# Kernel optimization log

Measured on AMD Instinct MI355X. Metric: run time of the kernel, lower is better.

## Reference

```python
"""Hybrid decoder layer (Hymba-style parallel head groups) over all positions at once.

Each layer:
  u = RMSNorm(h)
  one combined input projection of u -> columns partitioned into
    mLSTM group (4 heads): q, k (short causal conv + SiLU), v, output gate o, input gate i, forget gate f
    dilated sliding-window attention group (8 heads): q, k, v (QK-norm + rotary)
  mLSTM: chunkwise-parallel matrix memory with exponential input gate, sigmoid forget gate, max stabiliser
  attention: every head evaluates the three causal dilated patterns (128,1),(512,4),(2048,16);
             the three outputs are combined per position weighted by their softmax denominators
  concat(mLSTM heads, attention heads) -> one output projection -> residual
  u2 = RMSNorm(h); SwiGLU FFN -> residual

Inputs: x (BATCH, SEQ, D_MODEL) float32 plus per-layer parameters stacked over DEPTH.
Output: (BATCH, SEQ, D_MODEL).
"""
import jax
import jax.numpy as jnp
from jax import lax
import numpy as np

D_MODEL = 2048
BATCH = 2
SEQ = 4096
DEPTH = 1

M_HEADS = 4
A_HEADS = 8
M_V_DIM = D_MODEL // 2 // M_HEADS
M_QK_DIM = M_V_DIM // 2
A_HEAD_DIM = D_MODEL // 2 // A_HEADS
M_CHUNK = 64
CONV_WIDTH = 4
GATE_CAP = 15.0
ATTN_PATTERNS = ((128, 1), (512, 4), (2048, 16))
ROPE_THETA = 10000.0
NORM_EPS = 1e-6
D_FF = ((8 * D_MODEL + 3 * 256 - 1) // (3 * 256)) * 256
M_QK_WIDTH = M_HEADS * M_QK_DIM
M_V_WIDTH = M_HEADS * M_V_DIM
A_WIDTH = A_HEADS * A_HEAD_DIM
MIX_WIDTH = M_V_WIDTH + A_WIDTH
SPLIT_SIZES = (M_QK_WIDTH, M_QK_WIDTH, M_V_WIDTH, M_V_WIDTH, M_HEADS, M_HEADS, A_WIDTH, A_WIDTH, A_WIDTH)
IN_WIDTH = 2 * M_QK_WIDTH + 2 * M_V_WIDTH + 2 * M_HEADS + 3 * A_WIDTH


def rms_norm(x, w):
    xf = x.astype(jnp.float32)
    y = xf * lax.rsqrt(jnp.mean(xf * xf, axis=-1, keepdims=True) + NORM_EPS)
    return y * w.astype(jnp.float32)


def to_heads(t, n_heads):
    b, s, _ = t.shape
    return t.reshape(b, s, n_heads, -1).transpose(0, 2, 1, 3)


def from_heads(t):
    b, h, s, d = t.shape
    return t.transpose(0, 2, 1, 3).reshape(b, s, h * d)


def soft_cap(z):
    return GATE_CAP * jnp.tanh(z / GATE_CAP)


def causal_short_conv(x, w, b):
    k_width = w.shape[0]
    s = x.shape[1]
    xp = jnp.pad(x, ((0, 0), (k_width - 1, 0), (0, 0)))
    y = b
    for j in range(k_width):
        y = y + w[j] * xp[:, j:j + s]
    return y


def rope_tables(s, dim):
    inv_freq = ROPE_THETA ** (-jnp.arange(0, dim, 2, dtype=jnp.float32) / dim)
    ang = jnp.arange(s, dtype=jnp.float32)[:, None] * inv_freq[None, :]
    return jnp.cos(ang), jnp.sin(ang)


def apply_rope(x, cos, sin):
    half = x.shape[-1] // 2
    x1, x2 = x[..., :half], x[..., half:]
    return jnp.concatenate([x1 * cos - x2 * sin, x2 * cos + x1 * sin], axis=-1)


def mlstm_chunkwise(q, k, v, i_pre, f_pre):
    """q,k (B,H,S,Dk), v (B,H,S,Dv), i_pre/f_pre (B,H,S) -> h (B,H,S,Dv), all float32."""
    b, h, s, dk = q.shape
    dv = v.shape[-1]
    L = M_CHUNK
    nc = s // L
    q = q.reshape(b, h, nc, L, dk) * (dk ** -0.5)
    k = k.reshape(b, h, nc, L, dk)
    v = v.reshape(b, h, nc, L, dv)
    log_i = i_pre.reshape(b, h, nc, L)
    log_f = jax.nn.log_sigmoid(f_pre).reshape(b, h, nc, L)
    cum_f = jnp.cumsum(log_f, axis=-1)
    g = cum_f[..., -1]
    a = g[..., None] - cum_f + log_i
    m_loc = jnp.max(a, axis=-1)
    w_state = jnp.exp(a - m_loc[..., None])
    kv_c = jnp.einsum('bhcl,bhcld,bhcle->bhcde', w_state, k, v)
    n_c = jnp.einsum('bhcl,bhcld->bhcd', w_state, k)

    def step(carry, inp):
        c_st, n_st, m_st = carry
        kv, nn, ml, gg = inp
        m_new = jnp.maximum(gg + m_st, ml)
        s_old = jnp.exp(gg + m_st - m_new)
        s_new = jnp.exp(ml - m_new)
        c_new = s_old[..., None, None] * c_st + s_new[..., None, None] * kv
        n_new = s_old[..., None] * n_st + s_new[..., None] * nn
        return (c_new, n_new, m_new), (c_st, n_st, m_st)

    init = (jnp.zeros((b, h, dk, dv), jnp.float32), jnp.zeros((b, h, dk), jnp.float32),
            jnp.zeros((b, h), jnp.float32))
    xs = (jnp.moveaxis(kv_c, 2, 0), jnp.moveaxis(n_c, 2, 0), jnp.moveaxis(m_loc, 2, 0), jnp.moveaxis(g, 2, 0))
    _, (c_prev, n_prev, m_prev) = lax.scan(step, init, xs)
    c_prev = jnp.moveaxis(c_prev, 0, 2)
    n_prev = jnp.moveaxis(n_prev, 0, 2)
    m_prev = jnp.moveaxis(m_prev, 0, 2)

    causal = jnp.tril(jnp.ones((L, L), dtype=bool))
    d_log = cum_f[..., :, None] - cum_f[..., None, :] + log_i[..., None, :]
    d_log = jnp.where(causal, d_log, -jnp.inf)
    inter_log = cum_f + m_prev[..., None]
    m_t = jnp.maximum(inter_log, jnp.max(d_log, axis=-1))
    p_intra = jnp.exp(d_log - m_t[..., None])
    w_inter = jnp.exp(inter_log - m_t)
    s_qk = jnp.einsum('bhctd,bhcsd->bhcts', q, k) * p_intra
    num = (w_inter[..., None] * jnp.einsum('bhctd,bhcde->bhcte', q, c_prev)
           + jnp.einsum('bhcts,bhcse->bhcte', s_qk, v))
    den = w_inter * jnp.einsum('bhctd,bhcd->bhct', q, n_prev) + jnp.sum(s_qk, axis=-1)
    out = num / jnp.maximum(jnp.abs(den), jnp.exp(-m_t))[..., None]
    return out.reshape(b, h, s, dv)


def dilated_window_attention(q, k, v, window, dilation):
    """Causal: query t attends to t, t-d, ..., t-window. q,k,v (B,H,S,Dh) float32.
    Returns output (B,H,S,Dh) and log softmax denominator (B,H,S)."""
    b, h, s, dh = q.shape
    w_sub = window // dilation
    L = s // dilation
    nb = -(-L // w_sub)
    lp = nb * w_sub

    def to_sub(t):
        t = t.reshape(b, h, L, dilation, dh).transpose(0, 1, 3, 2, 4)
        return jnp.pad(t, ((0, 0), (0, 0), (0, 0), (0, lp - L), (0, 0)))

    def band(t):
        t = jnp.pad(t, ((0, 0), (0, 0), (0, 0), (w_sub, 0), (0, 0))).reshape(b, h, dilation, nb + 1, w_sub, dh)
        return jnp.concatenate([t[:, :, :, :-1], t[:, :, :, 1:]], axis=4)

    qb = to_sub(q).reshape(b, h, dilation, nb, w_sub, dh)
    kb = band(to_sub(k))
    vb = band(to_sub(v))
    scores = jnp.einsum('bhrnqd,bhrnkd->bhrnqk', qb, kb) * (dh ** -0.5)
    qi = jnp.arange(w_sub)[:, None]
    kj = jnp.arange(2 * w_sub)[None, :]
    blk = jnp.arange(nb)[:, None, None]
    dist = qi + w_sub - kj
    valid = (dist >= 0) & (dist <= w_sub) & (blk * w_sub + kj - w_sub >= 0)
    scores = jnp.where(valid, scores, -jnp.inf)
    m = jnp.max(scores, axis=-1, keepdims=True)
    p = jnp.exp(scores - m)
    den = jnp.sum(p, axis=-1)
    o = jnp.einsum('bhrnqk,bhrnkd->bhrnqd', p, vb) / den[..., None]
    lse = m[..., 0] + jnp.log(den)
    o = o.reshape(b, h, dilation, lp, dh)[:, :, :, :L].transpose(0, 1, 3, 2, 4).reshape(b, h, s, dh)
    lse = lse.reshape(b, h, dilation, lp)[:, :, :, :L].transpose(0, 1, 3, 2).reshape(b, h, s)
    return o, lse


def setup_inputs(seed: int = 0) -> dict:
    key = jax.random.key(seed)
    ks = jax.random.split(key, 20)
    f32 = jnp.float32

    def nrm(k, shape, scale):
        return jax.random.normal(k, shape, f32) * scale

    return {
        "x": nrm(ks[0], (BATCH, SEQ, D_MODEL), 1.0),
        "norm1_w": 1.0 + nrm(ks[1], (DEPTH, D_MODEL), 0.02),
        "w_in": nrm(ks[2], (DEPTH, D_MODEL, IN_WIDTH), D_MODEL ** -0.5),
        "conv_w": nrm(ks[3], (DEPTH, CONV_WIDTH, 2 * M_QK_WIDTH), CONV_WIDTH ** -0.5),
        "conv_b": nrm(ks[4], (DEPTH, 2 * M_QK_WIDTH), 0.01),
        "igate_b": nrm(ks[5], (DEPTH, M_HEADS), 0.1),
        "fgate_b": jnp.linspace(3.0, 6.0, M_HEADS, dtype=f32) + nrm(ks[6], (DEPTH, M_HEADS), 0.1),
        "q_norm_w": 1.0 + nrm(ks[7], (DEPTH, A_HEAD_DIM), 0.02),
        "k_norm_w": 1.0 + nrm(ks[8], (DEPTH, A_HEAD_DIM), 0.02),
        "mlstm_norm_w": 1.0 + nrm(ks[9], (DEPTH, M_HEADS, M_V_DIM), 0.02),
        "attn_norm_w": 1.0 + nrm(ks[10], (DEPTH, A_HEADS, A_HEAD_DIM), 0.02),
        "w_out": nrm(ks[11], (DEPTH, MIX_WIDTH, D_MODEL), MIX_WIDTH ** -0.5),
        "norm2_w": 1.0 + nrm(ks[12], (DEPTH, D_MODEL), 0.02),
        "w_gate": nrm(ks[13], (DEPTH, D_MODEL, D_FF), D_MODEL ** -0.5),
        "w_up": nrm(ks[14], (DEPTH, D_MODEL, D_FF), D_MODEL ** -0.5),
        "w_down": nrm(ks[15], (DEPTH, D_FF, D_MODEL), D_FF ** -0.5),
    }


def reference(x, norm1_w, w_in, conv_w, conv_b, igate_b, fgate_b, q_norm_w, k_norm_w,
              mlstm_norm_w, attn_norm_w, w_out, norm2_w, w_gate, w_up, w_down):
    dtype = x.dtype
    s = x.shape[1]
    cos, sin = rope_tables(s, A_HEAD_DIM)
    split_points = np.cumsum(SPLIT_SIZES)[:-1].tolist()
    h = x
    for l in range(DEPTH):
        u = rms_norm(h, norm1_w[l]).astype(dtype)
        proj = jnp.matmul(u, w_in[l]).astype(jnp.float32)
        mq, mk, mv, mo, mi, mf, aq, ak, av = jnp.split(proj, split_points, axis=-1)

        qk = jax.nn.silu(causal_short_conv(jnp.concatenate([mq, mk], axis=-1),
                                           conv_w[l].astype(jnp.float32), conv_b[l].astype(jnp.float32)))
        mq, mk = qk[..., :M_QK_WIDTH], qk[..., M_QK_WIDTH:]
        i_pre = soft_cap(mi + igate_b[l].astype(jnp.float32)).transpose(0, 2, 1)
        f_pre = soft_cap(mf + fgate_b[l].astype(jnp.float32)).transpose(0, 2, 1)
        hm = mlstm_chunkwise(to_heads(mq, M_HEADS), to_heads(mk, M_HEADS), to_heads(mv, M_HEADS), i_pre, f_pre)
        hm = rms_norm(hm, mlstm_norm_w[l][:, None, :])
        hm = from_heads(hm) * jax.nn.sigmoid(mo)

        qa = apply_rope(rms_norm(to_heads(aq, A_HEADS), q_norm_w[l]), cos, sin)
        ka = apply_rope(rms_norm(to_heads(ak, A_HEADS), k_norm_w[l]), cos, sin)
        va = to_heads(av, A_HEADS)
        outs = []
        lses = []
        for window, dilation in ATTN_PATTERNS:
            o_p, lse_p = dilated_window_attention(qa, ka, va, window, dilation)
            outs.append(o_p)
            lses.append(lse_p)
        alpha = jax.nn.softmax(jnp.stack(lses, axis=0), axis=0)
        ha = jnp.einsum('pbhs,pbhsd->bhsd', alpha, jnp.stack(outs, axis=0))
        ha = from_heads(rms_norm(ha, attn_norm_w[l][:, None, :]))

        mix = jnp.concatenate([hm, ha], axis=-1).astype(dtype)
        h = h + jnp.matmul(mix, w_out[l])

        u2 = rms_norm(h, norm2_w[l]).astype(dtype)
        ff = jax.nn.silu(jnp.matmul(u2, w_gate[l])) * jnp.matmul(u2, w_up[l])
        h = h + jnp.matmul(ff, w_down[l])
    return h.astype(dtype)
```

## Files before the change

### kernel.hip

```cpp
#include <hip/hip_runtime.h>
#include <cstdio>
#include <cstdint>

#define LAS __attribute__((address_space(3)))
#define GAS __attribute__((address_space(1)))
typedef unsigned short bf16;
typedef short bf16x8 __attribute__((ext_vector_type(8)));
typedef short s16x4 __attribute__((ext_vector_type(4)));
typedef float f32x4 __attribute__((ext_vector_type(4)));
typedef float f32x2 __attribute__((ext_vector_type(2)));
typedef unsigned u32x4 __attribute__((ext_vector_type(4)));
typedef unsigned u32x2 __attribute__((ext_vector_type(2)));
typedef __bf16 bf16x2_t __attribute__((ext_vector_type(2)));

constexpr int BATCH = 2, SEQ = 4096, DM = 2048, MTOK = BATCH * SEQ;
constexpr int INW = 6152, NPROJ = 6144, DFF = 5632, NGU = 2 * DFF;
constexpr int PC_MQ = 0, PC_MK = 512, PC_MO = 1024, PC_MV = 2048, PC_AQ = 3072, PC_AK = 4096, PC_AV = 5120;
constexpr float NORM_EPS = 1e-6f;
constexpr int NWAVES = 8;

constexpr size_t MiB = 1u << 20;
constexpr size_t WS_CTL = 0, CTL_ZERO_BYTES = 32 * 1024;
constexpr size_t WS_GLI = 1 * MiB;
constexpr size_t WS_GLF = WS_GLI + 128 * 1024;
// ... 322 lines not shown
#pragma unroll
    for (int i = 0; i < 8; ++i) v[i] = __builtin_nontemporal_load((const f32x4*)(src + (size_t)(8 * i) * t.ldw));
}
__device__ __forceinline__ void titem_finish(const TItem& t, const f32x4 (&v)[8], LAS float* scr, int lane) {
#pragma unroll
    for (int i = 0; i < 8; ++i) { const int kk = 8 * i + (lane >> 3); const float sc = t.kscale ? t.kscale[t.k0 + kk] : 1.0f; LAS float* d = scr + kk * 33 + (lane & 7) * 4;
        d[0] = v[i][0] * sc; d[1] = v[i][1] * sc; d[2] = v[i][2] * sc; d[3] = v[i][3] * sc; }
    LDS_WAIT(); asm volatile("" ::: "memory");
    const int c = lane & 7;
#pragma unroll
    for (int j = 0; j < 4; ++j) { const int n = (lane >> 3) + 8 * j; const LAS float* s = scr + (8 * c) * 33 + n;
        u32x4 o; o.x = cvtpk(s[0 * 33], s[1 * 33]); o.y = cvtpk(s[2 * 33], s[3 * 33]); o.z = cvtpk(s[4 * 33], s[5 * 33]); o.w = cvtpk(s[6 * 33], s[7 * 33]);
        *(u32x4*)(t.WT + (size_t)(t.ndst0 + n) * t.K + t.k0 + 8 * c) = o; }
    LDS_WAIT(); asm volatile("" ::: "memory");
}
__device__ __forceinline__ int win_src_col(int nd) {
    if (nd < 1024) return nd;
    if (nd < 2048) return nd + 1024;
    if (nd < 3072) return nd - 1024;
    return nd + 8;
}


__device__ __forceinline__ float scan_add64(float v, int lane) {
#pragma unroll
    for (int o = 1; o < 64; o <<= 1) { const float t = __shfl_up(v, o); if (lane >= o) v += t; }
    return v;
}
__device__ __forceinline__ float scan_max64(float v, int lane) {
#pragma unroll
    for (int o = 1; o < 64; o <<= 1) { const float t = __shfl_up(v, o); if (lane >= o) v = fmaxf(v, t); }
    return v;
}
template <bool ROWW>
__device__ __forceinline__ void conv_tile(const bf16* proj, const float* conv_w, const float* conv_b, int b, int c, int col0, int ch0, float rscale, float wlane, LAS unsigned char* tile, int tid) {
    const int rr = tid >> 4, cc = (tid & 15) * 8;
    float w[4][8], bb[8];
#pragma unroll
    for (int j = 0; j < 4; ++j) { const f32x4 w0 = *(const f32x4*)(conv_w + j * 1024 + ch0 + cc), w1 = *(const f32x4*)(conv_w + j * 1024 + ch0 + cc + 4);
        w[j][0] = w0[0]; w[j][1] = w0[1]; w[j][2] = w0[2]; w[j][3] = w0[3]; w[j][4] = w1[0]; w[j][5] = w1[1]; w[j][6] = w1[2]; w[j][7] = w1[3]; }
    { const f32x4 b0 = *(const f32x4*)(conv_b + ch0 + cc), b1 = *(const f32x4*)(conv_b + ch0 + cc + 4);
      bb[0] = b0[0]; bb[1] = b0[1]; bb[2] = b0[2]; bb[3] = b0[3]; bb[4] = b1[0]; bb[5] = b1[1]; bb[6] = b1[2]; bb[7] = b1[3]; }
#pragma unroll
    for (int half = 0; half < 2; ++half) {
        const int l = rr + 32 * half, t = c * 64 + l;
        float y[8];
#pragma unroll
        for (int e = 0; e < 8; ++e) y[e] = bb[e];
#pragma unroll
        for (int j = 0; j < 4; ++j) { const int tt = t - 3 + j;
            if (tt >= 0) { const u32x4 raw = *(const u32x4*)(proj + (size_t)(b * SEQ + tt) * NPROJ + col0 + cc); float x[8]; unpack8(raw, x);
#pragma unroll
                for (int e = 0; e < 8; ++e) y[e] += w[j][e] * x[e]; } }
        float sc = rscale;
        if (ROWW) sc *= __shfl(wlane, l);
#pragma unroll
        for (int e = 0; e < 8; ++e) y[e] = y[e] * __builtin_amdgcn_rcpf(1.0f + __expf(-y[e])) * sc;
        *(LAS u32x4*)(tile + l * 288 + cc * 2) = pack8(y);
    }
}
__device__ __forceinline__ void v_tile(const bf16* proj, int b, int c, int h, LAS unsigned char* tile, int tid) {
#pragma unroll
    for (int p = 0; p < 4; ++p) { const int row = p * 16 + (tid >> 5), ch = tid & 31;
        const u32x4 v = *(const u32x4*)(proj + (size_t)(b * SEQ + c * 64 + row) * NPROJ + PC_MV + h * 256 + ch * 8);
        *(LAS u32x4*)(tile + row * 544 + ch * 16) = v; }
}

__device__ __forceinline__ void q_prep(const bf16* qrow, const float* rcos, const float* rsin, const float* qnw, int tq, int g, bf16x8 (&qf)[4]) {
    float q[4][8]; float ss = 0.f;
#pragma unroll
    for (int ks = 0; ks < 4; ++ks) { const u32x4 raw = *(const u32x4*)(qrow + 32 * ks + 8 * g); unpack8(raw, q[ks]);
#pragma unroll
        for (int e = 0; e < 8; ++e) ss += q[ks][e] * q[ks][e]; }
    ss = xg_sum(ss);
    const float rq = __builtin_amdgcn_rsqf(ss * (1.0f / 128.0f) + NORM_EPS);
#pragma unroll
    for (int ks = 0; ks < 2; ++ks) {
        const int c0 = 32 * ks + 8 * g;
#pragma unroll
        for (int e4 = 0; e4 < 2; ++e4) {
            const f32x4 cs = *(const f32x4*)(rcos + tq * 64 + c0 + 4 * e4), sn = *(const f32x4*)(rsin + tq * 64 + c0 + 4 * e4);
            const f32x4 w1 = *(const f32x4*)(qnw + c0 + 4 * e4), w2 = *(const f32x4*)(qnw + 64 + c0 + 4 * e4);
#pragma unroll
            for (int e = 0; e < 4; ++e) { const float y1 = q[ks][4 * e4 + e] * rq * w1[e], y2 = q[ks + 2][4 * e4 + e] * rq * w2[e];
                q[ks][4 * e4 + e] = y1 * cs[e] - y2 * sn[e]; q[ks + 2][4 * e4 + e] = y2 * cs[e] + y1 * sn[e]; }
        }
    }
#pragma unroll
    for (int ks = 0; ks < 4; ++ks) { const u32x4 w = pack8(q[ks]); qf[ks] = __builtin_bit_cast(bf16x8, w); }
}
struct AUnit { int b, h, d, r, n; bf16* po0; float* pl0; };
template <bool FINAL>
__device__ __forceinline__ void attn_pair(bf16* proj, const float* rcos, const float* rsin, const float* qnw, const float* anw, const AUnit& ua, const AUnit& ub,
                                          LAS unsigned char* lds_all, bf16* po1, float* pl1, int tid_in, bool dry) {
    int tid = tid_in; asm volatile("" : "+v"(tid));
    const int lane = tid & 63, wave = __builtin_amdgcn_readfirstlane(tid >> 6);
    const int team = wave >> 2, w4 = wave & 3;
    const int b = team ? ub.b : ua.b, h = team ? ub.h : ua.h, d = team ? ub.d : ua.d, r = team ? ub.r : ua.r, n = team ? ub.n : ua.n;
    bf16* po0 = team ? ub.po0 : ua.po0; float* pl0 = team ? ub.pl0 : ua.pl0;
    LAS unsigned char* lds = lds_all + team * 36864;
    const int j = lane & 15, g = lane >> 4, qp = j >> 2, p = lane & 3;
    const int tt = tid & 255, srow = tt >> 4, sch = tt & 15;
    const bf16* kcol = proj + (size_t)b * SEQ * NPROJ + PC_AK + h * 128 + sch * 8;
    const bf16* vcol = kcol + (PC_AV - PC_AK);
    const int kt0 = (n == 0) ? 4 : 0;
    const int sub0 = 128 * (n - 1) + srow;
    u32x4 rk[2][2], rv[2][2];
#define AT_ISSUE(set, t) do { if ((t) < 8) { _Pragma("unroll") for (int hh_ = 0; hh_ < 2; ++hh_) { const size_t tok_ = (size_t)((sub0 + 32 * (t) + 16 * hh_) * d + r); \
        rk[set][hh_] = *(const u32x4*)(kcol + tok_ * NPROJ); rv[set][hh_] = *(const u32x4*)(vcol + tok_ * NPROJ); } } } while (0)
#define AT_WRITE(set, t) do { LAS unsigned char* Kn_ = lds + ((t) & 1) * 18432; _Pragma("unroll") for (int hh_ = 0; hh_ < 2; ++hh_) { \
        *(LAS u32x4*)(Kn_ + (srow + 16 * hh_) * 288 + sch * 16) = rk[set][hh_]; *(LAS u32x4*)(Kn_ + 9216 + (srow + 16 * hh_) * 288 + sch * 16) = rv[set][hh_]; } } while (0)
#define WG_BAR() do { asm volatile("s_waitcnt lgkmcnt(0)" ::: "memory"); __builtin_amdgcn_s_barrier(); asm volatile("" ::: "memory"); } while (0)
    AT_ISSUE(0, kt0); AT_ISSUE(1, kt0 + 1);
    bf16x8 qf[2][4]; int qi[2]; int tq[2];
    const int G0 = w4, G1 = 7 - w4;
    qi[0] = 16 * G0 + j; qi[1] = 16 * G1 + j; tq[0] = (128 * n + qi[0]) * d + r; tq[1] = (128 * n + qi[1]) * d + r;
    const int lo0 = G0 >> 1, lo1 = G1 >> 1;
#pragma unroll
    for (int gi = 0; gi < 2; ++gi) { const bf16* qrow = proj + (size_t)(b * SEQ + tq[gi]) * NPROJ + PC_AQ + h * 128 + 8 * g;
#pragma unroll
        for (int ks = 0; ks < 4; ++ks) qf[gi][ks] = *(const bf16x8*)(qrow + 32 * ks); }
    AT_WRITE(0, kt0);
    for (int kb_ = 0; kb_ < kt0; ++kb_) WG_BAR();
    WG_BAR();
    float m_run[2] = {-1e30f, -1e30f}, l_run[2] = {0.f, 0.f};
    f32x4 o[2][8];
    if (FINAL) {
#pragma unroll
        for (int gi = 0; gi < 2; ++gi) { const size_t trow = (size_t)(b * SEQ + tq[gi]);
            const float l0 = pl0[trow * 8 + h], l1 = pl1[trow * 8 + h]; const float m0 = fmaxf(l0, l1);
            const float a0 = __builtin_amdgcn_exp2f(l0 - m0), a1 = __builtin_amdgcn_exp2f(l1 - m0);
            m_run[gi] = m0; l_run[gi] = (g == 0) ? a0 + a1 : 0.f;
            const bf16* p0 = po0 + trow * 1024 + h * 128 + g * 8; const bf16* p1 = po1 + trow * 1024 + h * 128 + g * 8;
#pragma unroll
            for (int np = 0; np < 4; ++np) { const u32x4 x0 = *(const u32x4*)(p0 + 32 * np), x1 = *(const u32x4*)(p1 + 32 * np); float f0[8], f1[8]; unpack8(x0, f0); unpack8(x1, f1);
#pragma unroll
                for (int e = 0; e < 4; ++e) { o[gi][2 * np][e] = a0 * f0[e] + a1 * f1[e]; o[gi][2 * np + 1][e] = a0 * f0[4 + e] + a1 * f1[4 + e]; } }
        }
    } else {
#pragma unroll
        for (int gi = 0; gi < 2; ++gi)
#pragma unroll
            for (int nf = 0; nf < 8; ++nf) o[gi][nf] = (f32x4){0.f, 0.f, 0.f, 0.f};
    }
    const float SC = 0.08838834764831845f * 1.4426950408889634f;
    const float NEG = -__builtin_inff();
#define AT_SM(gi, kt, s0, s1) do { \
                float x[8]; float tmax = NEG; \
                _Pragma("unroll") for (int e = 0; e < 8; ++e) { const int kj = 32 * (kt) + 16 * (e >> 2) + 4 * g + (e & 3); const float sv = (e < 4) ? s0[e & 3] : s1[e & 3]; \
                    const bool valid = (kj >= qi[gi]) && (kj <= qi[gi] + 128); \
                    x[e] = valid ? sv * SC : NEG; tmax = fmaxf(tmax, x[e]); } \
                tmax = xg_max(tmax); \
                const float m_new = fmaxf(m_run[gi], tmax); \
                const float alpha = __builtin_amdgcn_exp2f(m_run[gi] - m_new); \
                float ps = 0.f; \
                _Pragma("unroll") for (int e = 0; e < 8; ++e) { x[e] = __builtin_amdgcn_exp2f(x[e] - m_new); ps += x[e]; } \
                l_run[gi] = l_run[gi] * alpha + ps; m_run[gi] = m_new; \
                _Pragma("unroll") for (int nf = 0; nf < 8; ++nf) o[gi][nf] = o[gi][nf] * alpha; \
                const u32x4 pw = pack8(x); pb[gi] = __builtin_bit_cast(bf16x8, pw); } while (0)
#define AT_ONE(gi, kt) do { \
            f32x4 sA = {0.f, 0.f, 0.f, 0.f}, sB = {0.f, 0.f, 0.f, 0.f}; \
            _Pragma("unroll") for (int ks = 0; ks < 4; ++ks) { \
                const bf16x8 k0 = *(const LAS bf16x8*)(Kt + j * 288 + (32 * ks + 8 * g) * 2), k1 = *(const LAS bf16x8*)(Kt + (16 + j) * 288 + (32 * ks + 8 * g) * 2); \
                sA = MFMA16(k0, qf[gi][ks], sA); sB = MFMA16(k1, qf[gi][ks], sB); } \
            bf16x8 pb[2]; AT_SM(gi, kt, sA, sB); \
            _Pragma("unroll") for (int nf = 0; nf < 8; ++nf) { \
                const s16x4 a0 = vtr(Vt + (4 * g + qp) * 288 + (16 * nf + 4 * p) * 2), a1 = vtr(Vt + (16 + 4 * g + qp) * 288 + (16 * nf + 4 * p) * 2); \
                o[gi][nf] = MFMA16(cat4(a0, a1), pb[gi], o[gi][nf]); } } while (0)
#define AT_STEP(kt, setn, setw) do { \
        LAS unsigned char* Kt = lds + ((kt) & 1) * 18432; LAS unsigned char* Vt = Kt + 9216; \
        AT_ISSUE(setn, (kt) + 2); \
        const bool act0 = (kt) >= lo0 && (kt) <= lo0 + 4, act1 = (kt) >= lo1 && (kt) <= lo1 + 4; \
        if (act0 && act1) { \
            f32x4 sA[2], sB[2]; sA[0] = (f32x4){0.f, 0.f, 0.f, 0.f}; sA[1] = sA[0]; sB[0] = sA[0]; sB[1] = sA[0]; \
            _Pragma("unroll") for (int ks = 0; ks < 4; ++ks) { \
                const bf16x8 k0 = *(const LAS bf16x8*)(Kt + j * 288 + (32 * ks + 8 * g) * 2), k1 = *(const LAS bf16x8*)(Kt + (16 + j) * 288 + (32 * ks + 8 * g) * 2); \
                sA[0] = MFMA16(k0, qf[0][ks], sA[0]); sB[0] = MFMA16(k1, qf[0][ks], sB[0]); sA[1] = MFMA16(k0, qf[1][ks], sA[1]); sB[1] = MFMA16(k1, qf[1][ks], sB[1]); } \
            bf16x8 pb[2]; \
            AT_SM(0, kt, sA[0], sB[0]); AT_SM(1, kt, sA[1], sB[1]); \
            _Pragma("unroll") for (int nf = 0; nf < 8; ++nf) { \
                const s16x4 a0 = vtr(Vt + (4 * g + qp) * 288 + (16 * nf + 4 * p) * 2), a1 = vtr(Vt + (16 + 4 * g + qp) * 288 + (16 * nf + 4 * p) * 2); \
                const bf16x8 vf = cat4(a0, a1); \
                o[0][nf] = MFMA16(vf, pb[0], o[0][nf]); o[1][nf] = MFMA16(vf, pb[1], o[1][nf]); } \
        } else if (act0) { AT_ONE(0, kt); } else if (act1) { AT_ONE(1, kt); } \
        if ((kt) + 1 < 8) AT_WRITE(setw, (kt) + 1); \
        WG_BAR(); } while (0)
#pragma unroll 1
    for (int kt = kt0; kt < 8; kt += 2) { AT_STEP(kt, 0, 1); AT_STEP(kt + 1, 1, 0); }
#undef AT_STEP
#undef AT_ONE
#undef AT_SM
#undef AT_ISSUE
#undef AT_WRITE
#pragma unroll
    for (int gi = 0; gi < 2; ++gi) {
        float lr = l_run[gi]; lr = xg_sum(lr);
        const float inv = __builtin_amdgcn_rcpf(lr);
        const float lse2 = m_run[gi] + __log2f(lr);
        const size_t trow = (size_t)(b * SEQ + tq[gi]);
        if (!FINAL) {
            bf16* pp = po0 + trow * 1024 + h * 128 + g * 8;
#pragma unroll
            for (int np = 0; np < 4; ++np) { const f32x4 va = o[gi][2 * np] * inv, vb = o[gi][2 * np + 1] * inv; u32x4 ww; ww.x = cvtpk(va[0], va[1]); ww.y = cvtpk(va[2], va[3]); ww.z = cvtpk(vb[0], vb[1]); ww.w = cvtpk(vb[2], vb[3]);
                if (!dry) *(u32x4*)(pp + 32 * np) = ww; }
            if (g == 0 && !dry) pl0[trow * 8 + h] = lse2;
        } else {
            bf16* qrow = proj + trow * NPROJ + PC_AQ + h * 128;
            float ss = 0.f;
#pragma unroll
            for (int nf = 0; nf < 8; ++nf) { const f32x4 v = o[gi][nf] * inv; o[gi][nf] = v; ss += (v[0] * v[0] + v[1] * v[1]) + (v[2] * v[2] + v[3] * v[3]); }
            ss = xg_sum(ss);
            const float rn = __builtin_amdgcn_rsqf(ss * (1.0f / 128.0f) + NORM_EPS);
#pragma unroll
            for (int nf = 0; nf < 8; ++nf) { const int e = 16 * nf + 4 * g; const f32x4 w = *(const f32x4*)(anw + h * 128 + e); const f32x4 v = o[gi][nf] * rn * w;
                u32x2 ww; ww.x = cvtpk(v[0], v[1]); ww.y = cvtpk(v[2], v[3]); if (!dry) *(u32x2*)(qrow + e) = ww; }
        }
    }
}

#ifndef PROBE_PHASE
#define PROBE_PHASE -1
#endif
#define REP_BEGIN(k) for (int rep_ = (PROBE_PHASE == (k)) ? 0 : 1; rep_ < 2; ++rep_) { const bool dry = (rep_ == 0) && (a.dry != 0); (void)dry; \
    int tid = threadIdx.x; asm volatile("" : "+v"(tid)); const int lane = tid & 63, wave = __builtin_amdgcn_readfirstlane(tid >> 6); \
    const int gw = vcu * NWAVES + wave, gt = vcu * (NWAVES * 64) + tid; (void)lane; (void)wave; (void)gw; (void)gt;
#define REP_END }

__global__ void __launch_bounds__(NWAVES * 64, 2) hymba_fwd(Args a) {
    extern __shared__ __attribute__((aligned(16))) unsigned char lds_raw[];
    LAS unsigned char* lds = (LAS unsigned char*)lds_raw;
    volatile LAS unsigned* MISC = (volatile LAS unsigned*)(lds + MISC_OFF);
// ... 93 lines not shown
            const int c0 = 4 * (tid & 15), rstride = NGT >> 4;
            for (int which = 0; which < 2; ++which) {
                const float* nw = which ? a.k_norm_w : a.q_norm_w; const int colb = which ? PC_AK : PC_AQ;
                const f32x4 w1 = *(const f32x4*)(nw + c0), w2 = *(const f32x4*)(nw + 64 + c0);
                for (int idx0 = gt >> 4; idx0 < MTOK * 8; idx0 += 4 * rstride) {
                    u32x2 r1[4], r2[4]; f32x4 cs[4], sn[4];
#pragma unroll
                    for (int q = 0; q < 4; ++q) { const int idx = idx0 + q * rstride;
                        if (idx < MTOK * 8) { const int m = idx >> 3, hh = idx & 7, pos = m & (SEQ - 1); const bf16* kp = proj + (size_t)m * NPROJ + colb + hh * 128;
                            r1[q] = *(const u32x2*)(kp + c0); r2[q] = *(const u32x2*)(kp + 64 + c0); cs[q] = *(const f32x4*)(rcos + pos * 64 + c0); sn[q] = *(const f32x4*)(rsin + pos * 64 + c0); } }
#pragma unroll
                    for (int q = 0; q < 4; ++q) { const int idx = idx0 + q * rstride;
                        if (idx < MTOK * 8) { const int m = idx >> 3, hh = idx & 7; bf16* kp = proj + (size_t)m * NPROJ + colb + hh * 128;
                            float x1[4] = {bf_lo(r1[q].x), bf_hi(r1[q].x), bf_lo(r1[q].y), bf_hi(r1[q].y)}, x2[4] = {bf_lo(r2[q].x), bf_hi(r2[q].x), bf_lo(r2[q].y), bf_hi(r2[q].y)};
                            float ss = 0.f;
#pragma unroll
                            for (int e = 0; e < 4; ++e) ss += x1[e] * x1[e] + x2[e] * x2[e];
                            ss = row16_sum(ss);
                            const float rk = __builtin_amdgcn_rsqf(ss * (1.0f / 128.0f) + NORM_EPS);
                            float o1[4], o2[4];
#pragma unroll
                            for (int e = 0; e < 4; ++e) { const float y1 = x1[e] * rk * w1[e], y2 = x2[e] * rk * w2[e]; o1[e] = y1 * cs[q][e] - y2 * sn[q][e]; o2[e] = y2 * cs[q][e] + y1 * sn[q][e]; }
                            u32x2 wv; wv.x = cvtpk(o1[0], o1[1]); wv.y = cvtpk(o1[2], o1[3]); if (!dry) *(u32x2*)(kp + c0) = wv;
                            wv.x = cvtpk(o2[0], o2[1]); wv.y = cvtpk(o2[2], o2[3]); if (!dry) *(u32x2*)(kp + 64 + c0) = wv; } }
                }
            }
        }
        LAS unsigned char* KW = lds; LAS unsigned char* VT = lds + 18432;
        const int g = lane >> 4, qp = (lane & 15) >> 2, p = lane & 3;
        for (int u = vcu; u < 512; u += G) {
            const int b = u >> 8, h = (u >> 6) & 3, c = u & 63;
            const int tok = b * SEQ + c * 64 + lane;
            const float li = gli[tok * 4 + h], lf = glf[tok * 4 + h];
            const float cf = scan_add64(lf, lane);
            const float gsum = __shfl(cf, 63);
            const float av = gsum - cf + li;
            const float ml = wave_max(av);
            const float wst = __expf(av - ml);
            if (tid == 0) { msc_g[u] = gsum; msc_ml[u] = ml; }
            conv_tile<true>(proj, a.conv_w, a.conv_b, b, c, PC_MK + h * 128, 512 + h * 128, 1.0f, wst, KW, tid);
            v_tile(proj, b, c, h, VT, tid);
            __syncthreads();
            f32x4 acc[8][2];
#pragma unroll
            for (int df = 0; df < 8; ++df) { acc[df][0] = (f32x4){0.f, 0.f, 0.f, 0.f}; acc[df][1] = (f32x4){0.f, 0.f, 0.f, 0.f}; }
#pragma unroll
            for (int kk = 0; kk < 2; ++kk) {
                bf16x8 bfr[2];
#pragma unroll
                for (int ef = 0; ef < 2; ++ef) { const int col = 32 * wave + 16 * ef + 4 * p;
                    bfr[ef] = cat4(vtr(VT + (32 * kk + 4 * g + qp) * 544 + col * 2), vtr(VT + (32 * kk + 16 + 4 * g + qp) * 544 + col * 2)); }
#pragma unroll
                for (int df = 0; df < 8; ++df) { const int col = 16 * df + 4 * p;
                    const bf16x8 af = cat4(vtr(KW + (32 * kk + 4 * g + qp) * 288 + col * 2), vtr(KW + (32 * kk + 16 + 4 * g + qp) * 288 + col * 2));
                    acc[df][0] = MFMA16(af, bfr[0], acc[df][0]); acc[df][1] = MFMA16(af, bfr[1], acc[df][1]); }
            }
#pragma unroll
            for (int ef = 0; ef < 2; ++ef) { const int e = 32 * wave + 16 * ef + (lane & 15);
#pragma unroll
                for (int df = 0; df < 8; ++df) { const f32x4 v = acc[df][ef]; u32x2 w; w.x = cvtpk(v[0], v[1]); w.y = cvtpk(v[2], v[3]);
                    *(u32x2*)(kvT + ((size_t)u * 256 + e) * 128 + 16 * df + 4 * g) = w; } }
            if (tid < 128) { float nsum = 0.f;
#pragma unroll 8
                for (int l = 0; l < 64; ++l) nsum += __uint_as_float((unsigned)(*(const LAS unsigned short*)(KW + l * 288 + tid * 2)) << 16);
                ncb[u * 128 + tid] = nsum; }
            __syncthreads();
        }
    REP_END
    xcd_barrier(bar);

    REP_BEGIN(3)
        LAS float* sg = (LAS float*)lds; LAS float* sml = sg + 512;
        for (int i = tid; i < 512; i += NWAVES * 64) { sg[i] = msc_g[i]; sml[i] = msc_ml[i]; }
        __syncthreads();
// ... 10 lines not shown
                for (int i = 0; i < 32; ++i) {
                    const float gg = sg[bh * 64 + cb + i], ml = sml[bh * 64 + cb + i];
                    const float mn = fmaxf(gg + m, ml), so = __expf(gg + m - mn), sn = __expf(ml - mn);
                    if (!dry) base[(size_t)(cb + i) * 16384] = cvtpk(c0, c1);
                    c0 = so * c0 + sn * bf_lo(xv[i]); c1 = so * c1 + sn * bf_hi(xv[i]); m = mn;
                }
            }
        }
        for (int id = gt; id < 8 * 128; id += NGT) {
            const int bh = id >> 7, dd = id & 127; float n = 0.f, m = 0.f;
            float* nb_ = ncb + (size_t)bh * 64 * 128 + dd;
#pragma unroll 1
            for (int cb = 0; cb < 64; cb += 32) {
                float xv[32];
#pragma unroll
                for (int i = 0; i < 32; ++i) xv[i] = nb_[(cb + i) * 128];
#pragma unroll
                for (int i = 0; i < 32; ++i) {
                    const float gg = sg[bh * 64 + cb + i], ml = sml[bh * 64 + cb + i];
                    const float mn = fmaxf(gg + m, ml), so = __expf(gg + m - mn), sn = __expf(ml - mn);
                    if (!dry) nb_[(cb + i) * 128] = n;
                    if (dd == 0) msc_mp[bh * 64 + cb + i] = m;
                    n = so * n + sn * xv[i]; m = mn;
                }
            }
        }
        __syncthreads();
    REP_END
    REP_BEGIN(4)
        for (int pidx = vcu; pidx < 512; pidx += G) {
            AUnit ua, ub;
            { const int u = pidx; ua = AUnit{u >> 8, (u >> 5) & 7, 4, (u >> 3) & 3, u & 7, op0, pl0}; }
            { const int v = pidx; const int bb = v >> 8; ub = AUnit{bb, (v >> 5) & 7, 16, (v >> 1) & 15, (v ^ bb) & 1, op1, pl1}; }
            attn_pair<false>(proj, rcos, rsin, a.q_norm_w, a.attn_norm_w, ua, ub, lds, nullptr, nullptr, tid, dry);
        }
    REP_END
    xcd_barrier(bar);

    REP_BEGIN(5)
        LAS unsigned char* QT = lds; LAS unsigned char* KT = lds + 18432; LAS unsigned char* VT = lds + 36864;
        LAS float* NP = (LAS float*)(lds + 71680); LAS float* XCH = (LAS float*)(lds + 72192); LAS unsigned char* CP = lds + 72704;
        const int j = lane & 15, g = lane >> 4, qp = j >> 2, p = lane & 3;
        const int tf = wave & 3, eh = wave >> 2;
        for (int u = vcu; u < 512; u += G) {
            const int b = u >> 8, h = (u >> 6) & 3, c = u & 63;
            const int tok = b * SEQ + c * 64 + lane;
            const float li = gli[tok * 4 + h], lf = glf[tok * 4 + h];
            const float cf = scan_add64(lf, lane);
            const float bvec = li - cf;
            const float pm = scan_max64(bvec, lane);
            const float mprev = msc_mp[u];
            const float Mv = fmaxf(mprev, pm);
            const float wiv = __expf(mprev - Mv), emtv = __expf(-cf - Mv);
            {
                const bf16* csrc = kvT + (size_t)u * 256 * 128 + (size_t)(tid >> 4) * 128 + (tid & 15) * 8;
                u32x4 cv[8];
#pragma unroll
                for (int it = 0; it < 8; ++it) cv[it] = *(const u32x4*)(csrc + (size_t)it * 32 * 128);
#pragma unroll
                for (int it = 0; it < 8; ++it) *(LAS u32x4*)(CP + (it * 32 + (tid >> 4)) * 288 + (tid & 15) * 16) = cv[it];
            }
            const int t_ = 16 * (wave & 3) + j;
            const bf16* orow_ = proj + (size_t)(b * SEQ + c * 64 + t_) * NPROJ;
            u32x2 mo_pre[8];
#pragma unroll
            for (int ef = 0; ef < 8; ++ef) mo_pre[ef] = *(const u32x2*)(orow_ + PC_MO + h * 256 + 128 * eh + 16 * ef + 4 * g);
            conv_tile<false>(proj, a.conv_w, a.conv_b, b, c, PC_MQ + h * 128, h * 128, 0.08838834764831845f, 0.f, QT, tid);
            conv_tile<false>(proj, a.conv_w, a.conv_b, b, c, PC_MK + h * 128, 512 + h * 128, 1.0f, 0.f, KT, tid);
            v_tile(proj, b, c, h, VT, tid);
            if (tid < 128) NP[tid] = ncb[u * 128 + tid];
            __syncthreads();
            const int t = 16 * tf + j;
            const float M_t = __shfl(Mv, t), wi_t = __shfl(wiv, t), emt_t = __shfl(emtv, t);
            bf16x8 qf[4];
#pragma unroll
            for (int ks = 0; ks < 4; ++ks) qf[ks] = *(const LAS bf16x8*)(QT + t * 288 + (32 * ks + 8 * g) * 2);
            float sp[4][4]; float rowsum = 0.f;
#pragma unroll
            for (int sf = 0; sf < 4; ++sf) {
                f32x4 sa = {0.f, 0.f, 0.f, 0.f};
#pragma unroll
                for (int ks = 0; ks < 4; ++ks) { const bf16x8 kfr = *(const LAS bf16x8*)(KT + (16 * sf + j) * 288 + (32 * ks + 8 * g) * 2); sa = MFMA16(kfr, qf[ks], sa); }
#pragma unroll
                for (int rg = 0; rg < 4; ++rg) { const int sidx = 16 * sf + 4 * g + rg; const float bs = __shfl(bvec, sidx);
                    const float pv = (sidx <= t) ? __expf(bs - M_t) : 0.f; sp[sf][rg] = sa[rg] * pv; rowsum += sp[sf][rg]; }
            }
            bf16x8 pb[2];
#pragma unroll
            for (int kk = 0; kk < 2; ++kk) { float tmp[8] = {sp[2 * kk][0], sp[2 * kk][1], sp[2 * kk][2], sp[2 * kk][3], sp[2 * kk + 1][0], sp[2 * kk + 1][1], sp[2 * kk + 1][2], sp[2 * kk + 1][3]};
                const u32x4 w = pack8(tmp); pb[kk] = __builtin_bit_cast(bf16x8, w); }
            f32x4 ai[8], ae[8];
#pragma unroll
            for (int ef = 0; ef < 8; ++ef) { ai[ef] = (f32x4){0.f, 0.f, 0.f, 0.f}; ae[ef] = (f32x4){0.f, 0.f, 0.f, 0.f}; }
#pragma unroll
            for (int kk = 0; kk < 2; ++kk) {
#pragma unroll
                for (int ef = 0; ef < 8; ++ef) { const int col = 128 * eh + 16 * ef + 4 * p;
                    const bf16x8 af = cat4(vtr(VT + (32 * kk + 4 * g + qp) * 544 + col * 2), vtr(VT + (32 * kk + 16 + 4 * g + qp) * 544 + col * 2));
                    ai[ef] = MFMA16(af, pb[kk], ai[ef]); }
            }
#pragma unroll
            for (int ef = 0; ef < 8; ++ef) {
#pragma unroll
                for (int ks = 0; ks < 4; ++ks) { const bf16x8 cfr = *(const LAS bf16x8*)(CP + (128 * eh + 16 * ef + j) * 288 + (32 * ks + 8 * g) * 2); ae[ef] = MFMA16(cfr, qf[ks], ae[ef]); }
            }
            float qn = 0.f;
#pragma unroll
            for (int ks = 0; ks < 4; ++ks) { float qv[8]; unpack8(__builtin_bit_cast(u32x4, qf[ks]), qv);
#pragma unroll
                for (int e = 0; e < 8; ++e) qn += qv[e] * NP[32 * ks + 8 * g + e]; }
            qn = xg_sum(qn);
            rowsum = xg_sum(rowsum);
            const float den = wi_t * qn + rowsum;
            const float dinv = __builtin_amdgcn_rcpf(fmaxf(fabsf(den), emt_t));
            float ssq = 0.f;
#pragma unroll
            for (int ef = 0; ef < 8; ++ef) { ai[ef] = (ae[ef] * wi_t + ai[ef]) * dinv; ssq += (ai[ef][0] * ai[ef][0] + ai[ef][1] * ai[ef][1]) + (ai[ef][2] * ai[ef][2] + ai[ef][3] * ai[ef][3]); }
            ssq = xg_sum(ssq);
            if (g == 0) XCH[eh * 64 + t] = ssq;
            __syncthreads();
            const float rn = __builtin_amdgcn_rsqf((XCH[t] + XCH[64 + t]) * (1.0f / 256.0f) + NORM_EPS);
            bf16* orow = proj + (size_t)(b * SEQ + c * 64 + t) * NPROJ;
#pragma unroll
            for (int ef = 0; ef < 8; ++ef) { const int e = 128 * eh + 16 * ef + 4 * g;
                const f32x4 nw = *(const f32x4*)(a.mlstm_norm_w + h * 256 + e);
                const u32x2 mo = mo_pre[ef];
                const float mof[4] = {bf_lo(mo.x), bf_hi(mo.x), bf_lo(mo.y), bf_hi(mo.y)};
                float r4[4];
#pragma unroll
                for (int e2 = 0; e2 < 4; ++e2) r4[e2] = ai[ef][e2] * rn * nw[e2] * __builtin_amdgcn_rcpf(1.0f + __expf(-mof[e2]));
                u32x2 w; w.x = cvtpk(r4[0], r4[1]); w.y = cvtpk(r4[2], r4[3]); if (!dry) *(u32x2*)(orow + PC_MV + h * 256 + e) = w; }
            __syncthreads();
        }
        for (int pidx = vcu; pidx < 256; pidx += G) {
            const AUnit ua{0, (pidx >> 5) & 7, 1, 0, pidx & 31, op0, pl0}, ub{1, (pidx >> 5) & 7, 1, 0, pidx & 31, op0, pl0};
            attn_pair<true>(proj, rcos, rsin, a.q_norm_w, a.attn_norm_w, ua, ub, lds, op1, pl1, tid, dry);
        }
    REP_END
    xcd_barrier(bar);

    REP_BEGIN(6)
        pg8::Gemm g{proj + PC_MV, WoutT, MTOK, DM, DM, NPROJ}; pg8::StaticOrder S; S.init(MTOK, DM, G, bx);
        pg8::EpiRes1 E{a.x, a.out, H1b, sumsq, DM, dry};
        pg8::gemm_phase<pg8::EpiRes1, false>(lds, g, S, E);
    REP_END
    xcd_barrier(bar);

    REP_BEGIN(7)
        pg8::Gemm g{H1b, WguT, MTOK, NGU, DM, DM}; pg8::StaticOrder S; S.init(MTOK, NGU, G, bx);
        LAS float* rsl = (LAS float*)(lds + RING_BYTES);
        { pg8::Unit uu; for (int i = 0; i < 8 && S.next(i, uu); ++i) if (tid < 256) rsl[i * 256 + tid] = __builtin_amdgcn_rsqf(sumsq[uu.pm * 256 + tid] * (1.0f / DM) + NORM_EPS); }
        __syncthreads();
        pg8::EpiSwiGLU E{FF, DFF, rsl, sumsq};
        pg8::gemm_phase<pg8::EpiSwiGLU, true>(lds, g, S, E);
        if (rep_ == 1) {
            const int nfull = (MTOK / 256) * (NGU / 256) - 5 * G;
            const int nidle = G - nfull;
            if (G == 256 ? (bx >= nfull) : true) {
                LAS float* scr = (LAS float*)(lds + wave * 16384);
                constexpr int I_DN = (DFF / 64) * (DM / 32);
                const int w0 = (G == 256) ? (bx - nfull) * NWAVES + wave : gw, nw = (G == 256) ? nidle * NWAVES : NGW;
                for (int it = w0; it < I_DN; it += nw) { const int nblk = DM / 32, kb = it / nblk, nb = it % nblk;
                    const TItem t{a.w_down, WdnT, nullptr, DM, DFF, nb * 32, nb * 32, kb * 64}; f32x4 v[8]; titem_load(t, v, lane); titem_finish(t, v, scr, lane); }
            }
        }
    REP_END
    xcd_barrier(bar);

    REP_BEGIN(8)
// ... 27 lines not shown
```

Before: 869.1 us.

## Use static softmax bound in attention and prefetch mLSTM conv/V loads early

Replaces the online-softmax running max in the dilated window attention with a fixed reference value derived from the QK-norm weight magnitudes (|q|,|k| bounded by RMS norm times weight), eliminating per-tile max reductions and rescaling of accumulators. Separately, global loads for the mLSTM conv inputs, V tile, carried state and normalizer are issued up front with clamped addresses so they overlap the gate scans. The static bound risks overflow/underflow if the bound is loose (capped at 60 in log2 units) and adds register pressure from the hoisted loads.

Result: faster. 851.2 us (-2.1%).

```diff
diff --git a/kernel.hip b/kernel.hip
--- a/kernel.hip
+++ b/kernel.hip
@@ -378,8 +378,16 @@
     for (int o = 1; o < 64; o <<= 1) { const float t = __shfl_up(v, o); if (lane >= o) v = fmaxf(v, t); }
     return v;
 }
+__device__ __forceinline__ void conv_issue(const bf16* proj, int b, int c, int col0, int tid, u32x4 (&raw)[2][4]) {
+    const int rr = tid >> 4, cc = (tid & 15) * 8;
+#pragma unroll
+    for (int half = 0; half < 2; ++half)
+#pragma unroll
+        for (int j = 0; j < 4; ++j) { const int tt = c * 64 + rr + 32 * half - 3 + j; const int ttc = tt < 0 ? 0 : tt;
+            raw[half][j] = *(const u32x4*)(proj + (size_t)(b * SEQ + ttc) * NPROJ + col0 + cc); }
+}
 template <bool ROWW>
-__device__ __forceinline__ void conv_tile(const bf16* proj, const float* conv_w, const float* conv_b, int b, int c, int col0, int ch0, float rscale, float wlane, LAS unsigned char* tile, int tid) {
+__device__ __forceinline__ void conv_finish(const u32x4 (&raw)[2][4], const float* conv_w, const float* conv_b, int c, int ch0, float rscale, float wlane, LAS unsigned char* tile, int tid) {
     const int rr = tid >> 4, cc = (tid & 15) * 8;
     float w[4][8], bb[8];
 #pragma unroll
@@ -394,10 +402,11 @@
 #pragma unroll
         for (int e = 0; e < 8; ++e) y[e] = bb[e];
 #pragma unroll
-        for (int j = 0; j < 4; ++j) { const int tt = t - 3 + j;
-            if (tt >= 0) { const u32x4 raw = *(const u32x4*)(proj + (size_t)(b * SEQ + tt) * NPROJ + col0 + cc); float x[8]; unpack8(raw, x);
-#pragma unroll
-                for (int e = 0; e < 8; ++e) y[e] += w[j][e] * x[e]; } }
+        for (int j = 0; j < 4; ++j) { const bool inb = (t - 3 + j) >= 0; u32x4 rz = raw[half][j];
+            rz.x = inb ? rz.x : 0u; rz.y = inb ? rz.y : 0u; rz.z = inb ? rz.z : 0u; rz.w = inb ? rz.w : 0u;
+            float x[8]; unpack8(rz, x);
+#pragma unroll
+            for (int e = 0; e < 8; ++e) y[e] += w[j][e] * x[e]; }
         float sc = rscale;
         if (ROWW) sc *= __shfl(wlane, l);
 #pragma unroll
@@ -405,11 +414,15 @@
         *(LAS u32x4*)(tile + l * 288 + cc * 2) = pack8(y);
     }
 }
-__device__ __forceinline__ void v_tile(const bf16* proj, int b, int c, int h, LAS unsigned char* tile, int tid) {
+__device__ __forceinline__ void v_issue(const bf16* proj, int b, int c, int h, int tid, u32x4 (&vv)[4]) {
 #pragma unroll
     for (int p = 0; p < 4; ++p) { const int row = p * 16 + (tid >> 5), ch = tid & 31;
-        const u32x4 v = *(const u32x4*)(proj + (size_t)(b * SEQ + c * 64 + row) * NPROJ + PC_MV + h * 256 + ch * 8);
-        *(LAS u32x4*)(tile + row * 544 + ch * 16) = v; }
+        vv[p] = *(const u32x4*)(proj + (size_t)(b * SEQ + c * 64 + row) * NPROJ + PC_MV + h * 256 + ch * 8); }
+}
+__device__ __forceinline__ void v_store(const u32x4 (&vv)[4], LAS unsigned char* tile, int tid) {
+#pragma unroll
+    for (int p = 0; p < 4; ++p) { const int row = p * 16 + (tid >> 5), ch = tid & 31;
+        *(LAS u32x4*)(tile + row * 544 + ch * 16) = vv[p]; }
 }
 
 __device__ __forceinline__ void q_prep(const bf16* qrow, const float* rcos, const float* rsin, const float* qnw, int tq, int g, bf16x8 (&qf)[4]) {
@@ -437,7 +450,7 @@
 }
 struct AUnit { int b, h, d, r, n; bf16* po0; float* pl0; };
 template <bool FINAL>
-__device__ __forceinline__ void attn_pair(bf16* proj, const float* rcos, const float* rsin, const float* qnw, const float* anw, const AUnit& ua, const AUnit& ub,
+__device__ __forceinline__ void attn_pair(bf16* proj, const float* rcos, const float* rsin, const float* qnw, const float* knw, const float* anw, const AUnit& ua, const AUnit& ub,
                                           LAS unsigned char* lds_all, bf16* po1, float* pl1, int tid_in, bool dry) {
     int tid = tid_in; asm volatile("" : "+v"(tid));
     const int lane = tid & 63, wave = __builtin_amdgcn_readfirstlane(tid >> 6);
@@ -452,8 +465,8 @@
     const int kt0 = (n == 0) ? 4 : 0;
     const int sub0 = 128 * (n - 1) + srow;
     u32x4 rk[2][2], rv[2][2];
-#define AT_ISSUE(set, t) do { if ((t) < 8) { _Pragma("unroll") for (int hh_ = 0; hh_ < 2; ++hh_) { const size_t tok_ = (size_t)((sub0 + 32 * (t) + 16 * hh_) * d + r); \
-        rk[set][hh_] = *(const u32x4*)(kcol + tok_ * NPROJ); rv[set][hh_] = *(const u32x4*)(vcol + tok_ * NPROJ); } } } while (0)
+#define AT_ISSUE(set, t) do { const int tc_ = ((t) < 8) ? (t) : 7; _Pragma("unroll") for (int hh_ = 0; hh_ < 2; ++hh_) { const size_t tok_ = (size_t)((sub0 + 32 * tc_ + 16 * hh_) * d + r); \
+        rk[set][hh_] = *(const u32x4*)(kcol + tok_ * NPROJ); rv[set][hh_] = *(const u32x4*)(vcol + tok_ * NPROJ); } } while (0)
 #define AT_WRITE(set, t) do { LAS unsigned char* Kn_ = lds + ((t) & 1) * 18432; _Pragma("unroll") for (int hh_ = 0; hh_ < 2; ++hh_) { \
         *(LAS u32x4*)(Kn_ + (srow + 16 * hh_) * 288 + sch * 16) = rk[set][hh_]; *(LAS u32x4*)(Kn_ + 9216 + (srow + 16 * hh_) * 288 + sch * 16) = rv[set][hh_]; } } while (0)
 #define WG_BAR() do { asm volatile("s_waitcnt lgkmcnt(0)" ::: "memory"); __builtin_amdgcn_s_barrier(); asm volatile("" ::: "memory"); } while (0)
@@ -469,14 +482,17 @@
     AT_WRITE(0, kt0);
     for (int kb_ = 0; kb_ < kt0; ++kb_) WG_BAR();
     WG_BAR();
-    float m_run[2] = {-1e30f, -1e30f}, l_run[2] = {0.f, 0.f};
+    float mref;
+    { const float bq = wave_max(fmaxf(fabsf(qnw[lane]), fabsf(qnw[64 + lane]))), bk = wave_max(fmaxf(fabsf(knw[lane]), fabsf(knw[64 + lane])));
+      mref = fminf(128.0f * 1.02f * 0.08838834764831845f * 1.4426950408889634f * bq * bk, 60.0f); }
+    float l_run[2] = {0.f, 0.f};
     f32x4 o[2][8];
     if (FINAL) {
 #pragma unroll
         for (int gi = 0; gi < 2; ++gi) { const size_t trow = (size_t)(b * SEQ + tq[gi]);
-            const float l0 = pl0[trow * 8 + h], l1 = pl1[trow * 8 + h]; const float m0 = fmaxf(l0, l1);
-            const float a0 = __builtin_amdgcn_exp2f(l0 - m0), a1 = __builtin_amdgcn_exp2f(l1 - m0);
-            m_run[gi] = m0; l_run[gi] = (g == 0) ? a0 + a1 : 0.f;
+            const float l0 = pl0[trow * 8 + h], l1 = pl1[trow * 8 + h];
+            const float a0 = __builtin_amdgcn_exp2f(l0 - mref), a1 = __builtin_amdgcn_exp2f(l1 - mref);
+            l_run[gi] = (g == 0) ? a0 + a1 : 0.f;
             const bf16* p0 = po0 + trow * 1024 + h * 128 + g * 8; const bf16* p1 = po1 + trow * 1024 + h * 128 + g * 8;
 #pragma unroll
             for (int np = 0; np < 4; ++np) { const u32x4 x0 = *(const u32x4*)(p0 + 32 * np), x1 = *(const u32x4*)(p1 + 32 * np); float f0[8], f1[8]; unpack8(x0, f0); unpack8(x1, f1);
@@ -490,19 +506,14 @@
             for (int nf = 0; nf < 8; ++nf) o[gi][nf] = (f32x4){0.f, 0.f, 0.f, 0.f};
     }
     const float SC = 0.08838834764831845f * 1.4426950408889634f;
-    const float NEG = -__builtin_inff();
+    const float nmref = -mref;
 #define AT_SM(gi, kt, s0, s1) do { \
-                float x[8]; float tmax = NEG; \
+                float x[8]; float ps = 0.f; \
                 _Pragma("unroll") for (int e = 0; e < 8; ++e) { const int kj = 32 * (kt) + 16 * (e >> 2) + 4 * g + (e & 3); const float sv = (e < 4) ? s0[e & 3] : s1[e & 3]; \
                     const bool valid = (kj >= qi[gi]) && (kj <= qi[gi] + 128); \
-                    x[e] = valid ? sv * SC : NEG; tmax = fmaxf(tmax, x[e]); } \
-                tmax = xg_max(tmax); \
-                const float m_new = fmaxf(m_run[gi], tmax); \
-                const float alpha = __builtin_amdgcn_exp2f(m_run[gi] - m_new); \
-                float ps = 0.f; \
-                _Pragma("unroll") for (int e = 0; e < 8; ++e) { x[e] = __builtin_amdgcn_exp2f(x[e] - m_new); ps += x[e]; } \
-                l_run[gi] = l_run[gi] * alpha + ps; m_run[gi] = m_new; \
-                _Pragma("unroll") for (int nf = 0; nf < 8; ++nf) o[gi][nf] = o[gi][nf] * alpha; \
+                    const float pe = __builtin_amdgcn_exp2f(__builtin_fmaf(sv, SC, nmref)); \
+                    x[e] = valid ? pe : 0.f; ps += x[e]; } \
+                l_run[gi] += ps; \
                 const u32x4 pw = pack8(x); pb[gi] = __builtin_bit_cast(bf16x8, pw); } while (0)
 #define AT_ONE(gi, kt) do { \
             f32x4 sA = {0.f, 0.f, 0.f, 0.f}, sB = {0.f, 0.f, 0.f, 0.f}; \
@@ -542,7 +553,7 @@
     for (int gi = 0; gi < 2; ++gi) {
         float lr = l_run[gi]; lr = xg_sum(lr);
         const float inv = __builtin_amdgcn_rcpf(lr);
-        const float lse2 = m_run[gi] + __log2f(lr);
+        const float lse2 = mref + __log2f(lr);
         const size_t trow = (size_t)(b * SEQ + tq[gi]);
         if (!FINAL) {
             bf16* pp = po0 + trow * 1024 + h * 128 + g * 8;
@@ -702,14 +713,17 @@
             const int b = u >> 8, h = (u >> 6) & 3, c = u & 63;
             const int tok = b * SEQ + c * 64 + lane;
             const float li = gli[tok * 4 + h], lf = glf[tok * 4 + h];
+            u32x4 rawk[2][4], vv[4];
+            conv_issue(proj, b, c, PC_MK + h * 128, tid, rawk);
+            v_issue(proj, b, c, h, tid, vv);
             const float cf = scan_add64(lf, lane);
             const float gsum = __shfl(cf, 63);
             const float av = gsum - cf + li;
             const float ml = wave_max(av);
             const float wst = __expf(av - ml);
             if (tid == 0) { msc_g[u] = gsum; msc_ml[u] = ml; }
-            conv_tile<true>(proj, a.conv_w, a.conv_b, b, c, PC_MK + h * 128, 512 + h * 128, 1.0f, wst, KW, tid);
-            v_tile(proj, b, c, h, VT, tid);
+            conv_finish<true>(rawk, a.conv_w, a.conv_b, c, 512 + h * 128, 1.0f, wst, KW, tid);
+            v_store(vv, VT, tid);
             __syncthreads();
             f32x4 acc[8][2];
 #pragma unroll
@@ -786,7 +800,7 @@
             AUnit ua, ub;
             { const int u = pidx; ua = AUnit{u >> 8, (u >> 5) & 7, 4, (u >> 3) & 3, u & 7, op0, pl0}; }
             { const int v = pidx; const int bb = v >> 8; ub = AUnit{bb, (v >> 5) & 7, 16, (v >> 1) & 15, (v ^ bb) & 1, op1, pl1}; }
-            attn_pair<false>(proj, rcos, rsin, a.q_norm_w, a.attn_norm_w, ua, ub, lds, nullptr, nullptr, tid, dry);
+            attn_pair<false>(proj, rcos, rsin, a.q_norm_w, a.k_norm_w, a.attn_norm_w, ua, ub, lds, nullptr, nullptr, tid, dry);
         }
     REP_END
     xcd_barrier(bar);
@@ -800,29 +814,31 @@
             const int b = u >> 8, h = (u >> 6) & 3, c = u & 63;
             const int tok = b * SEQ + c * 64 + lane;
             const float li = gli[tok * 4 + h], lf = glf[tok * 4 + h];
+            const float mprev = msc_mp[u];
+            const bf16* csrc = kvT + (size_t)u * 256 * 128 + (size_t)(tid >> 4) * 128 + (tid & 15) * 8;
+            u32x4 rawq[2][4], rawk[2][4], vv[4], cv[8];
+            conv_issue(proj, b, c, PC_MQ + h * 128, tid, rawq);
+            conv_issue(proj, b, c, PC_MK + h * 128, tid, rawk);
+            v_issue(proj, b, c, h, tid, vv);
+#pragma unroll
+            for (int it = 0; it < 8; ++it) cv[it] = *(const u32x4*)(csrc + (size_t)it * 32 * 128);
+            float npv = 0.f; if (tid < 128) npv = ncb[u * 128 + tid];
             const float cf = scan_add64(lf, lane);
             const float bvec = li - cf;
             const float pm = scan_max64(bvec, lane);
-            const float mprev = msc_mp[u];
             const float Mv = fmaxf(mprev, pm);
             const float wiv = __expf(mprev - Mv), emtv = __expf(-cf - Mv);
-            {
-                const bf16* csrc = kvT + (size_t)u * 256 * 128 + (size_t)(tid >> 4) * 128 + (tid & 15) * 8;
-                u32x4 cv[8];
-#pragma unroll
-                for (int it = 0; it < 8; ++it) cv[it] = *(const u32x4*)(csrc + (size_t)it * 32 * 128);
-#pragma unroll
-                for (int it = 0; it < 8; ++it) *(LAS u32x4*)(CP + (it * 32 + (tid >> 4)) * 288 + (tid & 15) * 16) = cv[it];
-            }
+            conv_finish<false>(rawq, a.conv_w, a.conv_b, c, h * 128, 0.08838834764831845f, 0.f, QT, tid);
+            conv_finish<false>(rawk, a.conv_w, a.conv_b, c, 512 + h * 128, 1.0f, 0.f, KT, tid);
+            v_store(vv, VT, tid);
+#pragma unroll
+            for (int it = 0; it < 8; ++it) *(LAS u32x4*)(CP + (it * 32 + (tid >> 4)) * 288 + (tid & 15) * 16) = cv[it];
             const int t_ = 16 * (wave & 3) + j;
             const bf16* orow_ = proj + (size_t)(b * SEQ + c * 64 + t_) * NPROJ;
             u32x2 mo_pre[8];
 #pragma unroll
             for (int ef = 0; ef < 8; ++ef) mo_pre[ef] = *(const u32x2*)(orow_ + PC_MO + h * 256 + 128 * eh + 16 * ef + 4 * g);
-            conv_tile<false>(proj, a.conv_w, a.conv_b, b, c, PC_MQ + h * 128, h * 128, 0.08838834764831845f, 0.f, QT, tid);
-            conv_tile<false>(proj, a.conv_w, a.conv_b, b, c, PC_MK + h * 128, 512 + h * 128, 1.0f, 0.f, KT, tid);
-            v_tile(proj, b, c, h, VT, tid);
-            if (tid < 128) NP[tid] = ncb[u * 128 + tid];
+            if (tid < 128) NP[tid] = npv;
             __syncthreads();
             const int t = 16 * tf + j;
             const float M_t = __shfl(Mv, t), wi_t = __shfl(wiv, t), emt_t = __shfl(emtv, t);
@@ -888,7 +904,7 @@
         }
         for (int pidx = vcu; pidx < 256; pidx += G) {
             const AUnit ua{0, (pidx >> 5) & 7, 1, 0, pidx & 31, op0, pl0}, ub{1, (pidx >> 5) & 7, 1, 0, pidx & 31, op0, pl0};
-            attn_pair<true>(proj, rcos, rsin, a.q_norm_w, a.attn_norm_w, ua, ub, lds, op1, pl1, tid, dry);
+            attn_pair<true>(proj, rcos, rsin, a.q_norm_w, a.k_norm_w, a.attn_norm_w, ua, ub, lds, op1, pl1, tid, dry);
         }
     REP_END
     xcd_barrier(bar);
```
